# Performance work log

Measured on AMD Instinct MI355X. Metric: run time of the kernel, lower is better.

The kernel has to match this reference:

```python
import math
import jax, jax.numpy as jnp
from jax import lax


D_MODEL = 1024
BATCH = 4
SEQ = 4096
DEPTH = 1
DEC_BATCH = 4
DEC_SEQ = 8192

D_MIX = D_MODEL
D_HYENA = D_MIX // 2
D_RET = D_MIX - D_HYENA
HYENA_ORDER = 2
N_RET_HEADS = 4
RET_HEAD_DIM = D_RET // N_RET_HEADS
RET_CHUNK = 128
D_FF = 2816
FILT_EMB = 33
FILT_BANDS = (FILT_EMB - 1) // 2
FILT_HIDDEN = 64
ROPE_BASE = 10000.0
NORM_EPS = 1e-6
HYENA_TARGET = 1e-2
FAST_DECAY_PCT = 0.3
SLOW_DECAY_PCT = 1.5
D_IN = (HYENA_ORDER + 1) * D_HYENA + 4 * D_RET


def rmsnorm(x, g):
    xf = x.astype(jnp.float32)
    y = xf * lax.rsqrt(jnp.mean(xf * xf, axis=-1, keepdims=True) + NORM_EPS)
    return (y * g.astype(jnp.float32)).astype(x.dtype)


def swiglu(h, w1, w3, w2):
    return (jax.nn.silu(h @ w1) * (h @ w3)) @ w2


def short_conv(u, w, b):
    L = u.shape[1]
    up = jnp.pad(u, ((0, 0), (1, 1), (0, 0)))
    return up[:, :L] * w[0] + up[:, 1:L + 1] * w[1] + up[:, 2:] * w[2] + b


def hyena_filters(L, w1, b1, w2, b2, w3, b3, w4, freq):
    f32 = jnp.float32
    t = jnp.linspace(0.0, 1.0, L, dtype=f32)[:, None]
    w = 2.0 * math.pi * jnp.arange(L, dtype=f32)[:, None] / L
    fb = jnp.linspace(1e-4, FILT_BANDS - 1, FILT_BANDS, dtype=f32)[None, :]
    z = jnp.concatenate([t, jnp.cos(fb * w), -jnp.sin(fb * w)], axis=-1)
    fr = freq.astype(f32)
    h = jnp.sin(fr * (z @ w1.astype(f32) + b1.astype(f32)))
    h = jnp.sin(fr * (h @ w2.astype(f32) + b2.astype(f32)))
    h = jnp.sin(fr * (h @ w3.astype(f32) + b3.astype(f32)))
    h = h @ w4.astype(f32)
    min_decay = math.log(HYENA_TARGET) / SLOW_DECAY_PCT
    max_decay = math.log(HYENA_TARGET) / FAST_DECAY_PCT
    deltas = jnp.linspace(min_decay, max_decay, D_HYENA, dtype=f32)
    window = jnp.exp(-t * jnp.abs(deltas)[None, :])
    h = h.reshape(L, HYENA_ORDER, 2, D_HYENA) * window[:, None, None, :]
    h = h / jnp.sum(jnp.abs(h), axis=0, keepdims=True)
    return jnp.transpose(h, (1, 2, 0, 3))


def bidir_long_conv(z, hf, hb):
    L = z.shape[1]
    k = jnp.concatenate([hf, jnp.zeros((1, hf.shape[1]), hf.dtype), hb[1:][::-1]], axis=0)
    Z = jnp.fft.rfft(z, n=2 * L, axis=1)
    K = jnp.fft.rfft(k, n=2 * L, axis=0)
    return jnp.fft.irfft(Z * K[None], n=2 * L, axis=1)[:, :L]


def hyena_mixer(u, sw, sb, fw1, fb1, fw2, fb2, fw3, fb3, fw4, freq, bias):
    L = u.shape[1]
    u = short_conv(u, sw, sb).astype(jnp.float32)
    v = u[..., :D_HYENA]
    gates = (u[..., D_HYENA:2 * D_HYENA], u[..., 2 * D_HYENA:])
    hs = hyena_filters(L, fw1, fb1, fw2, fb2, fw3, fb3, fw4, freq)
    bias = bias.astype(jnp.float32)
    z = v
    for n in range(HYENA_ORDER):
        z = gates[n] * (bidir_long_conv(z, hs[n, 0], hs[n, 1]) + bias[n] * z)
    return z


def rotary(x):
    L, d = x.shape[2], x.shape[3]
    inv = 1.0 / (ROPE_BASE ** (jnp.arange(0, d, 2, dtype=jnp.float32) / d))
    ang = jnp.arange(L, dtype=jnp.float32)[:, None] * inv[None, :]
    c, s = jnp.cos(ang), jnp.sin(ang)
    x1, x2 = x[..., :d // 2], x[..., d // 2:]
    return jnp.concatenate([x1 * c - x2 * s, x1 * s + x2 * c], axis=-1)


def retention_one_dir(q, k, v, lg, inclusive):
    B, H, L, d = q.shape
    C = RET_CHUNK
    n = L // C
    idx = jnp.arange(C, dtype=jnp.float32)
    diff = idx[:, None] - idx[None, :]
    mask = (diff >= 0) if inclusive else (diff > 0)
    Dm = jnp.where(mask[None], jnp.exp(jnp.maximum(diff, 0.0)[None] * lg[:, None, None]), 0.0)
    qc = q.reshape(B, H, n, C, d)
    kc = k.reshape(B, H, n, C, d)
    vc = v.reshape(B, H, n, C, d)
    s = jnp.einsum('bhncd,bhnjd->bhncj', qc, kc) * Dm[None, :, None]
    intra = jnp.einsum('bhncj,bhnje->bhnce', s, vc)
    wk = jnp.exp((C - 1 - idx)[None, :] * lg[:, None])
    wq = jnp.exp((idx + 1)[None, :] * lg[:, None])
    gC = jnp.exp(C * lg)
    kw = kc * wk[None, :, None, :, None]
    xs = (jnp.moveaxis(kw, 2, 0), jnp.moveaxis(vc, 2, 0))

    def step(R, kv):
        kk, vv = kv
        Rn = R * gC[None, :, None, None] + jnp.einsum('bhcd,bhce->bhde', kk, vv)
        return Rn, R

    _, states = lax.scan(step, jnp.zeros((B, H, d, d), jnp.float32), xs)
    cross = jnp.einsum('bhncd,nbhde->bhnce', qc * wq[None, :, None, :, None], states)
    return (intra + cross).reshape(B, H, L, d)


def retention_mixer(u, lg_f, lg_b):
    B, L, _ = u.shape
    u = u.astype(jnp.float32)

    def heads(t):
        return t.reshape(B, L, N_RET_HEADS, RET_HEAD_DIM).transpose(0, 2, 1, 3)

    q = rotary(heads(u[..., :D_RET]))
    k = rotary(heads(u[..., D_RET:2 * D_RET])) * (RET_HEAD_DIM ** -0.5)
    v = heads(u[..., 2 * D_RET:3 * D_RET])
    g = u[..., 3 * D_RET:]
    lg_f = lg_f.astype(jnp.float32)
    lg_b = lg_b.astype(jnp.float32)
    o_f = retention_one_dir(q, k, v, lg_f, True)
    o_b = jnp.flip(retention_one_dir(jnp.flip(q, 2), jnp.flip(k, 2), jnp.flip(v, 2), lg_b, False), 2)
    o = o_f + o_b
    o = o * lax.rsqrt(jnp.mean(o * o, axis=-1, keepdims=True) + NORM_EPS)
    o = o.transpose(0, 2, 1, 3).reshape(B, L, D_RET)
    return jax.nn.silu(g) * o


def _layer(x, p):
    h = rmsnorm(x, p['ffn1_pre_g'])
    x = x + 0.5 * rmsnorm(swiglu(h, p['ffn1_w1'], p['ffn1_w3'], p['ffn1_w2']), p['ffn1_post_g'])
    h = rmsnorm(x, p['mix_pre_g'])
    u = h @ p['w_in']
    nh = (HYENA_ORDER + 1) * D_HYENA
    y_h = hyena_mixer(u[..., :nh], p['short_w'], p['short_b'], p['filt_w1'], p['filt_b1'],
                      p['filt_w2'], p['filt_b2'], p['filt_w3'], p['filt_b3'], p['filt_w4'],
                      p['filt_freq'], p['hyena_bias'])
    y_r = retention_mixer(u[..., nh:], p['ret_log_decay_f'], p['ret_log_decay_b'])
    y = jnp.concatenate([y_h, y_r], axis=-1).astype(x.dtype) @ p['w_out']
    x = x + rmsnorm(y, p['mix_post_g'])
    h = rmsnorm(x, p['ffn2_pre_g'])
    x = x + 0.5 * rmsnorm(swiglu(h, p['ffn2_w1'], p['ffn2_w3'], p['ffn2_w2']), p['ffn2_post_g'])
    return x


def setup_inputs(seed: int = 0) -> dict:
    key = jax.random.key(seed)
    ks = jax.random.split(key, 32)
    f32 = jnp.float32

    def nrm(k, shape, scale):
        return jax.random.normal(k, shape, f32) * scale

    def gain(k):
        return 1.0 + 0.02 * jax.random.normal(k, (DEPTH, D_MODEL), f32)

    base = jnp.log(1.0 - 2.0 ** (-5.0 - jnp.arange(N_RET_HEADS, dtype=f32)))
    return {
        'x_prompt': jax.random.normal(ks[0], (BATCH, SEQ, D_MODEL), f32),
        'x_sample': jax.random.normal(ks[1], (DEC_BATCH, DEC_SEQ, D_MODEL), f32),
        'ffn1_pre_g': gain(ks[2]),
        'ffn1_w1': nrm(ks[3], (DEPTH, D_MODEL, D_FF), D_MODEL ** -0.5),
        'ffn1_w3': nrm(ks[4], (DEPTH, D_MODEL, D_FF), D_MODEL ** -0.5),
        'ffn1_w2': nrm(ks[5], (DEPTH, D_FF, D_MODEL), D_FF ** -0.5),
        'ffn1_post_g': gain(ks[6]),
        'mix_pre_g': gain(ks[7]),
        'w_in': nrm(ks[8], (DEPTH, D_MODEL, D_IN), D_MODEL ** -0.5),
        'short_w': nrm(ks[9], (DEPTH, 3, (HYENA_ORDER + 1) * D_HYENA), 3 ** -0.5),
        'short_b': nrm(ks[10], (DEPTH, (HYENA_ORDER + 1) * D_HYENA), 0.02),
        'filt_w1': nrm(ks[11], (DEPTH, FILT_EMB, FILT_HIDDEN), FILT_EMB ** -0.5),
        'filt_b1': nrm(ks[12], (DEPTH, FILT_HIDDEN), 0.1),
        'filt_w2': nrm(ks[13], (DEPTH, FILT_HIDDEN, FILT_HIDDEN), FILT_HIDDEN ** -0.5),
        'filt_b2': nrm(ks[14], (DEPTH, FILT_HIDDEN), 0.1),
        'filt_w3': nrm(ks[15], (DEPTH, FILT_HIDDEN, FILT_HIDDEN), FILT_HIDDEN ** -0.5),
        'filt_b3': nrm(ks[16], (DEPTH, FILT_HIDDEN), 0.1),
        'filt_w4': nrm(ks[17], (DEPTH, FILT_HIDDEN, HYENA_ORDER * 2 * D_HYENA), FILT_HIDDEN ** -0.5),
        'filt_freq': 1.0 + 0.1 * jax.random.normal(ks[18], (DEPTH, FILT_HIDDEN), f32),
        'hyena_bias': nrm(ks[19], (DEPTH, HYENA_ORDER, D_HYENA), 0.1),
        'ret_log_decay_f': base[None, :] * (1.0 + 0.02 * jax.random.normal(ks[20], (DEPTH, N_RET_HEADS), f32)),
        'ret_log_decay_b': base[None, :] * (1.0 + 0.02 * jax.random.normal(ks[21], (DEPTH, N_RET_HEADS), f32)),
        'w_out': nrm(ks[22], (DEPTH, D_MIX, D_MODEL), D_MIX ** -0.5),
        'mix_post_g': gain(ks[23]),
        'ffn2_pre_g': gain(ks[24]),
        'ffn2_w1': nrm(ks[25], (DEPTH, D_MODEL, D_FF), D_MODEL ** -0.5),
        'ffn2_w3': nrm(ks[26], (DEPTH, D_MODEL, D_FF), D_MODEL ** -0.5),
        'ffn2_w2': nrm(ks[27], (DEPTH, D_FF, D_MODEL), D_FF ** -0.5),
        'ffn2_post_g': gain(ks[28]),
    }


def reference(x_prompt, x_sample, ffn1_pre_g, ffn1_w1, ffn1_w3, ffn1_w2, ffn1_post_g,
              mix_pre_g, w_in, short_w, short_b, filt_w1, filt_b1, filt_w2, filt_b2,
              filt_w3, filt_b3, filt_w4, filt_freq, hyena_bias, ret_log_decay_f,
              ret_log_decay_b, w_out, mix_post_g, ffn2_pre_g, ffn2_w1, ffn2_w3, ffn2_w2,
              ffn2_post_g):
    def run(x):
        for l in range(DEPTH):
            p = dict(ffn1_pre_g=ffn1_pre_g[l], ffn1_w1=ffn1_w1[l], ffn1_w3=ffn1_w3[l],
                     ffn1_w2=ffn1_w2[l], ffn1_post_g=ffn1_post_g[l], mix_pre_g=mix_pre_g[l],
                     w_in=w_in[l], short_w=short_w[l], short_b=short_b[l],
                     filt_w1=filt_w1[l], filt_b1=filt_b1[l], filt_w2=filt_w2[l],
                     filt_b2=filt_b2[l], filt_w3=filt_w3[l], filt_b3=filt_b3[l],
                     filt_w4=filt_w4[l], filt_freq=filt_freq[l], hyena_bias=hyena_bias[l],
                     ret_log_decay_f=ret_log_decay_f[l], ret_log_decay_b=ret_log_decay_b[l],
                     w_out=w_out[l], mix_post_g=mix_post_g[l], ffn2_pre_g=ffn2_pre_g[l],
                     ffn2_w1=ffn2_w1[l], ffn2_w3=ffn2_w3[l], ffn2_w2=ffn2_w2[l],
                     ffn2_post_g=ffn2_post_g[l])
            x = _layer(x, p)
        return x

    y_prompt = run(x_prompt)
    y_sample = run(x_sample)
    return (y_prompt, y_sample)
```

## Files before the change

### kernel.hip

```cpp
#include <hip/hip_runtime.h>
#include <hip/hip_fp16.h>
#include <hip/hip_cooperative_groups.h>
#include <cstdio>
namespace cg = cooperative_groups;

#define LAS __attribute__((address_space(3)))
typedef unsigned short bf16_t;
typedef short bf16x8 __attribute__((ext_vector_type(8)));
typedef float f32x4 __attribute__((ext_vector_type(4)));
typedef float v2f __attribute__((ext_vector_type(2)));
typedef unsigned u32x4 __attribute__((ext_vector_type(4)));
typedef unsigned u32x2 __attribute__((ext_vector_type(2)));

#ifndef EXTRA_SYNCS
#define EXTRA_SYNCS 0
#endif
#ifndef REP7
#define REP7 1
#endif
#ifndef REP5
#define REP5 1
#endif
#ifndef REP_TR
#define REP_TR 1
// ... 419 lines not shown
        else if (n < 2560) row = 2560 + perm_qk(n - 2048);
        else if (n < 3072) row = 1536 + (n - 2560);
        else row = 3072 + (n - 3072);
    }
    *(u32x4*)(dst + (size_t)row * dstld + k0 + kk8) = w;
    if (row2 >= 0) *(u32x4*)(dst + (size_t)row2 * dstld + k0 + kk8) = w;
    __syncthreads();
}

__device__ void phase0_transposes(const Params& p, LAS float* tile) {
    for (int t = blockIdx.x; t < 5376 * REP_TR; t += gridDim.x) {
        int r = t % 5376;
        if (r < 704) { transpose_tile(p.in[3], 2816, (r / 44) * 64, (r % 44) * 64, (bf16_t*)(p.ws + OFF_WUP1), 1024, 0, tile); continue; } r -= 704;
        if (r < 704) { transpose_tile(p.in[4], 2816, (r / 44) * 64, (r % 44) * 64, (bf16_t*)(p.ws + OFF_WUP1), 1024, 1, tile); continue; } r -= 704;
        if (r < 704) { transpose_tile(p.in[5], 1024, (r / 16) * 64, (r % 16) * 64, (bf16_t*)(p.ws + OFF_WDN1), 2816, 2, tile); continue; } r -= 704;
        if (r < 896) { transpose_tile(p.in[8], 3584, (r / 56) * 64, (r % 56) * 64, (bf16_t*)(p.ws + OFF_WIN), 1024, 3, tile); continue; } r -= 896;
        if (r < 256) { transpose_tile(p.in[22], 1024, (r / 16) * 64, (r % 16) * 64, (bf16_t*)(p.ws + OFF_WOUT), 1024, 2, tile); continue; } r -= 256;
        if (r < 704) { transpose_tile(p.in[25], 2816, (r / 44) * 64, (r % 44) * 64, (bf16_t*)(p.ws + OFF_WUP2), 1024, 0, tile); continue; } r -= 704;
        if (r < 704) { transpose_tile(p.in[26], 2816, (r / 44) * 64, (r % 44) * 64, (bf16_t*)(p.ws + OFF_WUP2), 1024, 1, tile); continue; } r -= 704;
        transpose_tile(p.in[27], 1024, (r / 16) * 64, (r % 16) * 64, (bf16_t*)(p.ws + OFF_WDN2), 2816, 2, tile);
    }
}

__device__ void phase0_rot(const Params& p) {
    v2f* rot = (v2f*)(p.ws + OFF_ROT);
    for (int i = blockIdx.x * 512 + threadIdx.x; i < 8192 * 64; i += gridDim.x * 512) {
        const int pos = i >> 6, f = i & 63;
        const float inv = 1.0f / powf(10000.0f, (float)(2 * f) / 128.0f);
        const float ang = (float)pos * inv;
        float s, c; sincosf(ang, &s, &c);
        v2f cs; cs.x = c; cs.y = s;
        rot[i] = cs;
    }
}

__device__ __forceinline__ const float* x_row(const Params& p, int r) { return r < T_P ? p.in[0] + (size_t)r * 1024 : p.in[1] + (size_t)(r - T_P) * 1024; }
__device__ __forceinline__ void load_bf_row(const char* base, int lane, float (&v)[16]) {
#pragma unroll
    for (int i = 0; i < 4; ++i) { const u32x2 w = *(const u32x2*)(base + (lane * 4 + 256 * i) * 2); v[4 * i] = bflo(w.x); v[4 * i + 1] = bfhi(w.x); v[4 * i + 2] = bflo(w.y); v[4 * i + 3] = bfhi(w.y); }
}
__device__ __forceinline__ void store_bf_row(char* base, int lane, const float (&v)[16]) {
#pragma unroll
    for (int i = 0; i < 4; ++i) { u32x2 w; w.x = pack_bf(v[4 * i], v[4 * i + 1]); w.y = pack_bf(v[4 * i + 2], v[4 * i + 3]); *(u32x2*)(base + (lane * 4 + 256 * i) * 2) = w; }
}
__device__ __forceinline__ void load_f_row(const float* base, int lane, float (&v)[16]) {
#pragma unroll
    for (int i = 0; i < 4; ++i) { const f32x4 w = *(const f32x4*)(base + lane * 4 + 256 * i); v[4 * i] = w[0]; v[4 * i + 1] = w[1]; v[4 * i + 2] = w[2]; v[4 * i + 3] = w[3]; }
}
__device__ __forceinline__ float row_rs(const float (&v)[16]) { float ss = 0.f;
#pragma unroll
    for (int i = 0; i < 16; ++i) ss += v[i] * v[i];
    ss = wave_sum(ss); return rsqrtf(ss * (1.0f / 1024.0f) + 1e-6f); }

template <int mode>
__device__ __forceinline__ void row_finish(char* slot, int lane, float (&x)[16], float (&f)[16], float (&d)[16], const float (&g0)[16], const float (&g1)[16]) {
    if (mode == 0) {
        const float rs = row_rs(x); float h[16];
#pragma unroll
        for (int i = 0; i < 16; ++i) h[i] = x[i] * rs * g0[i];
        store_bf_row(slot + 2048, lane, h);
    } else {
        const float rs = row_rs(f);
        const float sc = (mode == 2) ? 1.0f : 0.5f;
        if (mode == 3) {
#pragma unroll
            for (int i = 0; i < 4; ++i) { f32x4 w;
#pragma unroll
                for (int j = 0; j < 4; ++j) w[j] = x[4 * i + j] + d[4 * i + j] + sc * f[4 * i + j] * rs * g0[4 * i + j];
                *(f32x4*)(slot + (lane * 4 + 256 * i) * 4) = w; }
        } else {
            float xn[16];
#pragma unroll
            for (int i = 0; i < 16; ++i) { float bb = sc * f[i] * rs * g0[i]; if (mode == 2) bb += d[i]; d[i] = bb; xn[i] = x[i] + bb; }
            store_bf_row(slot, lane, d);
            const float rs2 = row_rs(xn); float h[16];
#pragma unroll
            for (int i = 0; i < 16; ++i) h[i] = xn[i] * rs2 * g1[i];
            store_bf_row(slot + 2048, lane, h);
        }
    }
}
template <int mode>
__device__ void row_phase(const Params& p, const float* g0p, const float* g1p, int rep = 1) {
    const int lane = threadIdx.x & 63, gw = blockIdx.x * 8 + (threadIdx.x >> 6), nw = gridDim.x * 8;
    float g0[16], g1[16];
    load_f_row(g0p, lane, g0);
    if (g1p) load_f_row(g1p, lane, g1); else load_f_row(g0p, lane, g1);
    const int total = T_ALL * rep;
    for (int rr = gw; rr < total; rr += 2 * nw) {
        const bool two = rr + nw < total;
        const int r0 = rr % T_ALL, r1 = two ? (rr + nw) % T_ALL : r0;
        char* slot0 = (char*)p.out + (size_t)r0 * 4096; char* slot1 = (char*)p.out + (size_t)r1 * 4096;
        float x0[16], f0[16], d0[16], x1[16], f1[16], d1[16];
        load_f_row(x_row(p, r0), lane, x0); load_f_row(x_row(p, r1), lane, x1);
        if (mode >= 1) { load_bf_row(slot0 + 2048, lane, f0); load_bf_row(slot1 + 2048, lane, f1); }
        if (mode >= 2) { load_bf_row(slot0, lane, d0); load_bf_row(slot1, lane, d1); }
        row_finish<mode>(slot0, lane, x0, f0, d0, g0, g1);
        if (two) row_finish<mode>(slot1, lane, x1, f1, d1, g0, g1);
    }
}

__device__ void filter_unit(const Params& p, int unit, LAS unsigned char* lds) {
    const int Lsel = unit >= 64 ? 1 : 0, L = Lsel ? 8192 : 4096, t0 = (Lsel ? unit - 64 : unit) * 64;
    LAS float* zs = (LAS float*)lds;
    LAS float* hA = zs + 64 * 33;
    LAS float* hB = hA + 64 * 65;
    LAS float* Ws = hB + 64 * 65;
    LAS bf16_t* h3b = (LAS bf16_t*)(Ws + 64 * 64);
    LAS bf16_t* w4t = h3b + 64 * 72;
    const int tid = threadIdx.x;
    const float* W1 = p.in[11]; const float* B1 = p.in[12]; const float* W2 = p.in[13]; const float* B2 = p.in[14];
    const float* W3 = p.in[15]; const float* B3 = p.in[16]; const float* W4 = p.in[17]; const float* FR = p.in[18];
    __syncthreads();
    if (tid < 64) {
        const int t = t0 + tid;
        zs[tid * 33] = (float)t / (float)(L - 1);
        const float w = 6.283185307179586f * (float)t / (float)L;
#pragma unroll 1
        for (int b = 0; b < 16; ++b) { const float fb = 1e-4f + (float)b * ((15.0f - 1e-4f) / 15.0f); const float a = fb * w; float s, c; sincosf(a, &s, &c);
            zs[tid * 33 + 1 + b] = c; zs[tid * 33 + 17 + b] = -s; }
    }
    for (int i = tid; i < 33 * 64; i += 512) Ws[i] = W1[i];
    __syncthreads();
    const int t = tid & 63, kg = tid >> 6;
#pragma unroll 1
    for (int layer = 0; layer < 3; ++layer) {
        const LAS float* hin = layer == 0 ? zs : (layer == 1 ? hA : hB);
        LAS float* hout = layer == 1 ? hB : hA;
        const int istr = layer == 0 ? 33 : 65, nin = layer == 0 ? 33 : 64;
        const float* Bp = layer == 0 ? B1 : (layer == 1 ? B2 : B3);
        float a[8];
#pragma unroll
        for (int i = 0; i < 8; ++i) a[i] = Bp[kg * 8 + i];
#pragma unroll 4
        for (int j = 0; j < nin; ++j) { const float hv = hin[t * istr + j];
            const f32x4 w0 = *(const LAS f32x4*)(Ws + j * 64 + kg * 8), w1 = *(const LAS f32x4*)(Ws + j * 64 + kg * 8 + 4);
            a[0] += hv * w0[0]; a[1] += hv * w0[1]; a[2] += hv * w0[2]; a[3] += hv * w0[3]; a[4] += hv * w1[0]; a[5] += hv * w1[1]; a[6] += hv * w1[2]; a[7] += hv * w1[3]; }
        __syncthreads();
        const float* Wn = layer == 0 ? W2 : W3;
        if (layer < 2) for (int i = tid; i < 64 * 64; i += 512) Ws[i] = Wn[i];
#pragma unroll
        for (int i = 0; i < 8; ++i) { const float hv = sinf(FR[kg * 8 + i] * a[i]); if (layer < 2) hout[t * 65 + kg * 8 + i] = hv; else h3b[t * 72 + kg * 8 + i] = f2bf(hv); }
        __syncthreads();
    }
    const int wid = tid >> 6, lane = tid & 63, lr = lane & 15, lq = lane >> 4;
    bf16x8 afr[4][2];
#pragma unroll
    for (int mt = 0; mt < 4; ++mt)
#pragma unroll
        for (int ks = 0; ks < 2; ++ks) afr[mt][ks] = *(const LAS bf16x8*)(h3b + (16 * mt + lr) * 72 + 32 * ks + lq * 8);
    __half* hraw = (__half*)(p.ws + OFF_HRAW) + (Lsel ? (size_t)2048 * 4096 : (size_t)0);
// ... 102 lines not shown
                        for (int j = 0; j < 16; ++j) v[j].x = __half2float(__ushort_as_half(stage[lt + j * S1]));
                        __syncthreads();
                        stage_conv_row<NT, L>(ct1 + (size_t)c * L, lt, w0, w1, w2, b, stage);
                        __syncthreads();
#pragma unroll
                        for (int j = 0; j < 16; ++j) v[j].y = __half2float(__ushort_as_half(stage[lt + j * S1]));
                    } else {
#pragma unroll
                        for (int j = 0; j < 16; ++j) { const float2 zf = __half22float2(__builtin_bit_cast(__half2, zp[j * NT + lt])); v[j].x = zf.x; v[j].y = zf.y; }
                    }
#pragma unroll
                    for (int j = 16; j < 32; ++j) { v[j].x = 0.f; v[j].y = 0.f; }
                }
                pass1_fwd<C>(v, lt, buf);
            }
            __syncthreads();
            pass2<C, false>(opaque_i(lt_in), buf);
            __syncthreads();
            if (st == 0) { pass3_filter<C>(opaque_i(lt_in), buf, ks, p.in[19][o * 512 + c]); __syncthreads(); continue; }
            pass3_fused<C>(opaque_i(lt_in), buf, ks);
            __syncthreads();
            pass2<C, true>(opaque_i(lt_in), buf);
            __syncthreads();
            {
                const int lt = opaque_i(lt_in);
                const int ch = (o == 0 ? 512 : 1024) + c;
                const float w0 = SW[ch], w1 = SW[1536 + ch], w2 = SW[3072 + ch], b = SB[ch];
                v2f v[32];
                pass1_inv<C>(v, lt, buf);
                float yx[16], yy[16];
#pragma unroll
                for (int n1 = 0; n1 < 16; ++n1) { const v2f y = v[brev_c(n1, 5)] * (1.0f / (float)N); yx[n1] = y.x; yy[n1] = y.y; }
                stage_conv_row<NT, L>(ct0 + (size_t)ch * L, lt, w0, w1, w2, b, stage);
                __syncthreads();
#pragma unroll
                for (int n1 = 0; n1 < 16; ++n1) yx[n1] *= __half2float(__ushort_as_half(stage[lt + n1 * S1]));
                __syncthreads();
                stage_conv_row<NT, L>(ct1 + (size_t)ch * L, lt, w0, w1, w2, b, stage);
                __syncthreads();
#pragma unroll
                for (int n1 = 0; n1 < 16; ++n1) yy[n1] *= __half2float(__ushort_as_half(stage[lt + n1 * S1]));
#pragma unroll
                for (int n1 = 0; n1 < 16; ++n1) { const int t = lt + n1 * S1;
                    if (o == 0) { zp[n1 * NT + lt] = __builtin_bit_cast(unsigned, __floats2half2_rn(yx[n1], yy[n1])); }
                    else if (do_store) { ctw[(size_t)rb0 * 2048 + (size_t)c * L + t] = f2bf(yx[n1]); ctw[(size_t)rb1 * 2048 + (size_t)c * L + t] = f2bf(yy[n1]); } }
            }
            __syncthreads();
        }
    }
}

__device__ __forceinline__ char* sbuf_addr(const Params& p, int unit, int e, int dp) { return (char*)p.out + ((size_t)unit * 32 + (e >> 2)) * 4096 + 2048 + (e & 3) * 512 + dp * 2; }

__device__ void ret_state_unit(const Params& p, int unit, LAS unsigned char* lds) {
    const int h = unit & 3, gc = unit >> 2, r0 = gc * 128; int rb, L; row_info(r0, rb, L); const int t0 = r0 - rb;
    const bf16_t* Kk = (const bf16_t*)(p.ws + OFF_K) + (size_t)r0 * 512 + h * 128;
    const bf16_t* vT = (const bf16_t*)(p.ws + OFF_CT) + (size_t)rb * 2048 + (size_t)(1536 + h * 128) * L + t0;
    const int tid = opaque_i(threadIdx.x), wid = tid >> 6, lane = tid & 63, lr = lane & 15, lq = lane >> 4;
    LAS unsigned char* lK = lds; LAS unsigned char* lV = lds + 34816;
    {
        u32x4 rk[4], rv[4];
#pragma unroll
        for (int i = 0; i < 4; ++i) { const int q = tid + i * 512, row = q >> 4, c16 = q & 15;
            const int jr = q & 127, dc = q >> 7;
            rk[i] = *(const u32x4*)(Kk + (size_t)jr * 512 + dc * 8); rv[i] = *(const u32x4*)(vT + (size_t)row * L + c16 * 8); }
#pragma unroll
        for (int i = 0; i < 4; ++i) { const int q = tid + i * 512, row = q >> 4, c16 = q & 15;
            const int jr = q & 127, dc = q >> 7;
            LAS unsigned short* kt = (LAS unsigned short*)(lK + (dc * 8) * 272 + jr * 2);
            kt[0 * 136] = (unsigned short)(rk[i].x & 0xffffu); kt[1 * 136] = (unsigned short)(rk[i].x >> 16);
            kt[2 * 136] = (unsigned short)(rk[i].y & 0xffffu); kt[3 * 136] = (unsigned short)(rk[i].y >> 16);
            kt[4 * 136] = (unsigned short)(rk[i].z & 0xffffu); kt[5 * 136] = (unsigned short)(rk[i].z >> 16);
            kt[6 * 136] = (unsigned short)(rk[i].w & 0xffffu); kt[7 * 136] = (unsigned short)(rk[i].w >> 16);
            *(LAS u32x4*)(lV + row * 272 + c16 * 16) = rv[i]; }
    }
    __syncthreads();
    const bool bwd = wid >= 4;
    const float lg = bwd ? p.in[21][h] : p.in[20][h];
    f32x4 acc[2][8];
#pragma unroll
    for (int a = 0; a < 2; ++a)
#pragma unroll
        for (int b = 0; b < 8; ++b) acc[a][b] = (f32x4){0.f, 0.f, 0.f, 0.f};
#pragma unroll
    for (int ks = 0; ks < 4; ++ks) {
        const int j0 = 32 * ks + lq * 8;
        float wk[8];
#pragma unroll
        for (int i = 0; i < 8; ++i) { const int j = j0 + i; wk[i] = __expf(lg * (float)(bwd ? j : 127 - j)); }
        bf16x8 a[2];
#pragma unroll
        for (int mt = 0; mt < 2; ++mt) { const int d = (32 * wid + 16 * mt + lr) & 127;
            const u32x4 raw = *(const LAS u32x4*)(lK + d * 272 + j0 * 2);
            u32x4 w;
            w.x = pack_bf(bflo(raw.x) * wk[0], bfhi(raw.x) * wk[1]); w.y = pack_bf(bflo(raw.y) * wk[2], bfhi(raw.y) * wk[3]);
            w.z = pack_bf(bflo(raw.z) * wk[4], bfhi(raw.z) * wk[5]); w.w = pack_bf(bflo(raw.w) * wk[6], bfhi(raw.w) * wk[7]);
            a[mt] = __builtin_bit_cast(bf16x8, w); }
#pragma unroll
        for (int nt = 0; nt < 8; ++nt) { const int e = 16 * nt + lr;
            const bf16x8 b = *(const LAS bf16x8*)(lV + e * 272 + j0 * 2);
#pragma unroll
            for (int mt = 0; mt < 2; ++mt) acc[mt][nt] = __builtin_amdgcn_mfma_f32_16x16x32_bf16(a[mt], b, acc[mt][nt], 0, 0, 0); }
        __builtin_amdgcn_sched_barrier(0);
    }
#pragma unroll
    for (int mt = 0; mt < 2; ++mt)
#pragma unroll
        for (int nt = 0; nt < 8; ++nt) { const int dp = 32 * wid + 16 * mt + lq * 4, e = 16 * nt + lr;
            u32x2 w; w.x = pack_bf(acc[mt][nt][0], acc[mt][nt][1]); w.y = pack_bf(acc[mt][nt][2], acc[mt][nt][3]);
            *(u32x2*)sbuf_addr(p, unit, e, dp) = w; }
    __syncthreads();
}

__device__ void ret_scan(const Params& p) {
#pragma unroll 1
    for (int gid = blockIdx.x * 512 + threadIdx.x; gid < 131072; gid += gridDim.x * 512) {
    const int dg = gid & 31, e = (gid >> 5) & 127, h = (gid >> 12) & 3, bb = gid >> 14;
    const bool bwd = dg >= 16;
    const float gC = __expf(128.0f * (bwd ? p.in[21][h] : p.in[20][h]));
    const int nc = bb < 4 ? 32 : 64, gc0 = row_base(bb) / 128;
    float run[8];
#pragma unroll
    for (int i = 0; i < 8; ++i) run[i] = 0.f;
#pragma unroll 1
    for (int it = 0; it < nc; it += 4) {
        u32x4 s[4]; char* ad[4];
#pragma unroll
        for (int q = 0; q < 4; ++q) { const int n = bwd ? (nc - 1 - it - q) : (it + q); ad[q] = sbuf_addr(p, (gc0 + n) * 4 + h, e, dg * 8); s[q] = *(const u32x4*)ad[q]; }
#pragma unroll
        for (int q = 0; q < 4; ++q) {
            u32x4 w; w.x = pack_bf(run[0], run[1]); w.y = pack_bf(run[2], run[3]); w.z = pack_bf(run[4], run[5]); w.w = pack_bf(run[6], run[7]);
            *(u32x4*)ad[q] = w;
            run[0] = gC * run[0] + bflo(s[q].x); run[1] = gC * run[1] + bfhi(s[q].x); run[2] = gC * run[2] + bflo(s[q].y); run[3] = gC * run[3] + bfhi(s[q].y);
            run[4] = gC * run[4] + bflo(s[q].z); run[5] = gC * run[5] + bfhi(s[q].z); run[6] = gC * run[6] + bflo(s[q].w); run[7] = gC * run[7] + bfhi(s[q].w);
        }
    }
    }
}

__device__ void ret_out_unit(const Params& p, int unit, LAS unsigned char* lds, bool do_store = true) {
    const int h = unit & 3, gc = unit >> 2, r0 = gc * 128; int rb, L; row_info(r0, rb, L); const int t0 = r0 - rb;
    bf16_t* Q = (bf16_t*)(p.ws + OFF_Q) + (size_t)r0 * 512 + h * 128;
    const bf16_t* Kk = (const bf16_t*)(p.ws + OFF_K) + (size_t)r0 * 512 + h * 128;
    const bf16_t* SG = (const bf16_t*)(p.ws + OFF_SG) + (size_t)r0 * 512 + h * 128;
    const bf16_t* vT = (const bf16_t*)(p.ws + OFF_CT) + (size_t)rb * 2048 + (size_t)(1536 + h * 128) * L + t0;
    const int tid = opaque_i(threadIdx.x), wid = tid >> 6, lane = tid & 63, lr = lane & 15, lq = lane >> 4;
    const float lgf = p.in[20][h], lgb = p.in[21][h];
    LAS unsigned char* lK = lds;
    LAS unsigned char* lV = lds + 34816;
    LAS unsigned char* lR = lds + 69632;
    bf16x8 qa[4];
    {
        u32x4 rr[8];
#pragma unroll
        for (int i = 0; i < 8; ++i) { const int q = tid + i * 512, row = q >> 5, c16 = q & 31; rr[i] = *(const u32x4*)sbuf_addr(p, unit, row, c16 * 8); }
#pragma unroll
        for (int i = 0; i < 8; ++i) { const int q = tid + i * 512, row = q >> 5, c16 = q & 31; *(LAS u32x4*)(lR + row * 528 + c16 * 16) = rr[i]; }
    }
    {
        u32x4 rk[4], rv[4];
#pragma unroll
        for (int i = 0; i < 4; ++i) { const int q = tid + i * 512, row = q >> 4, c16 = q & 15;
            rk[i] = *(const u32x4*)(Kk + (size_t)row * 512 + c16 * 8); rv[i] = *(const u32x4*)(vT + (size_t)row * L + c16 * 8); }
#pragma unroll
        for (int ks = 0; ks < 4; ++ks) qa[ks] = *(const bf16x8*)(Q + (size_t)(16 * wid + lr) * 512 + 32 * ks + lq * 8);
#pragma unroll
        for (int i = 0; i < 4; ++i) { const int q = tid + i * 512, row = q >> 4, c16 = q & 15;
            *(LAS u32x4*)(lK + row * 272 + c16 * 16) = rk[i]; *(LAS u32x4*)(lV + row * 272 + c16 * 16) = rv[i]; }
    }
    __syncthreads();
    f32x4 s[8];
#pragma unroll
    for (int nt = 0; nt < 8; ++nt) { s[nt] = (f32x4){0.f, 0.f, 0.f, 0.f};
#pragma unroll
        for (int ks = 0; ks < 4; ++ks) { const bf16x8 b = *(const LAS bf16x8*)(lK + (16 * nt + lr) * 272 + (32 * ks + lq * 8) * 2);
            s[nt] = __builtin_amdgcn_mfma_f32_16x16x32_bf16(qa[ks], b, s[nt], 0, 0, 0); }
        __builtin_amdgcn_sched_barrier(0); }
    __syncthreads();
    LAS bf16_t* Pw = (LAS bf16_t*)lK + wid * (16 * 136);
#pragma unroll
    for (int nt = 0; nt < 8; ++nt)
#pragma unroll
        for (int r = 0; r < 4; ++r) { const int i = 16 * wid + lq * 4 + r, j = 16 * nt + lr, diff = i - j;
// ... 124 lines not shown
            __builtin_amdgcn_fence(__ATOMIC_RELEASE, "agent");
            asm volatile("s_waitcnt vmcnt(0)" ::: "memory");
            const unsigned og = xb_add(&bar[XB_TOP], 1u);
            const unsigned tg = og / nx;
            if (og + 1u == (tg + 1u) * nx) xb_add(&bar[XB_TOPGEN], 1u);
            else XB_SPIN(xb_ld(&bar[XB_TOPGEN]) == tg, bar);
            __builtin_amdgcn_fence(__ATOMIC_ACQUIRE, "agent");
            xb_add(&bar[XB_XGEN(b.x)], 1u);
            asm volatile("s_waitcnt vmcnt(0)" ::: "memory");
        } else {
            XB_SPIN(xb_ld(&bar[XB_XGEN(b.x)]) == gen, bar);
            __builtin_amdgcn_fence(__ATOMIC_ACQUIRE, "agent");
            asm volatile("s_waitcnt vmcnt(0)" ::: "memory");
        }
    }
    __syncthreads();
}


__device__ __attribute__((noinline)) void xcd_barrier_call(unsigned* bar, unsigned x, volatile LAS unsigned* st) { XcdBarrier b; b.bar = bar; b.x = x; b.st = st; xcd_barrier(b); }

typedef FftCfg<32, 32, 16, 512> CfgBig;
typedef FftCfg<32, 16, 16, 256> CfgSmall;

#define PHASE_SYNC() do { if (ph_hi - ph_lo > 1) xcd_barrier_call(xb.bar, xb.x, xb.st); } while (0)
#ifndef HY_REP
#define HY_REP 1
#endif
#ifndef DUP_MASK
#define DUP_MASK 0
#endif
#ifndef PHASE_MASK
#define PHASE_MASK 0x1fff
#endif
#define RUN(ph) (((PHASE_MASK >> (ph)) & 1) && ph_lo <= (ph) && (ph) < ph_hi)

__global__ void __launch_bounds__(512, 2) hybrid_forward(Params p) {
    cg::grid_group grid = cg::this_grid();
    extern __shared__ __attribute__((aligned(16))) unsigned char smem[];
    LAS unsigned char* lds = (LAS unsigned char*)smem;
    const int ph_lo = p.ph_lo, ph_hi = p.ph_hi;
    const int tid = threadIdx.x;
    bf16_t* slotB = (bf16_t*)((char*)p.out + 2048);
    pg8::StaticOrder S;
    volatile LAS unsigned* xb_words = (volatile LAS unsigned*)(lds + SMEM_BYTES);
    if (tid < 4) xb_words[tid] = 0u;
    __syncthreads();
    XcdBarrier xb = xcd_barrier_post((unsigned*)(p.ws + OFF_BAR), xb_words);

    if (RUN(0)) { auto phf = [&]() {
        phase0_transposes(p, (LAS float*)lds);
        phase0_rot(p);
        for (int u = blockIdx.x; u < 192 * REP_FILT; u += gridDim.x) filter_unit(p, u % 192, lds);
        row_phase<0>(p, p.in[2], nullptr, REP_ROW0);
    }; phf(); if ((DUP_MASK >> 0) & 1) phf(); }
    if (ph_lo < 1 && ph_hi > 1) grid.sync();
    if (RUN(1)) { auto phf = [&]() {
        pg8::Gemm g{slotB, (const bf16_t*)(p.ws + OFF_WUP1), T_ALL, 5632, 1024, 2048, 1024, 1 << 30, 0l};
        S.init(g.M, g.N, gridDim.x, blockIdx.x);
        pg8::gemm_phase(lds, g, S, pg8::EpiSwiglu{(bf16_t*)(p.ws + OFF_G), 2816});
    }; phf(); if ((DUP_MASK >> 1) & 1) phf(); }
    if (ph_lo < 2 && ph_hi > 2) PHASE_SYNC();
    if (RUN(2)) { auto phf = [&]() {
        pg8::Gemm g{(const bf16_t*)(p.ws + OFF_G), (const bf16_t*)(p.ws + OFF_WDN1), T_ALL, 1024, 2816, 2816, 2816, 1 << 30, 0l};
        S.init(g.M, g.N, gridDim.x, blockIdx.x);
        pg8::gemm_phase(lds, g, S, pg8::EpiBf16{slotB, 2048});
    }; phf(); if ((DUP_MASK >> 2) & 1) phf(); }
    if (ph_lo < 3 && ph_hi > 3) { PHASE_SYNC();
#pragma unroll 1
        for (int rep = 0; rep < EXTRA_SYNCS; ++rep) xcd_barrier_call(xb.bar, xb.x, xb.st); }
    if (RUN(3)) { auto phf = [&]() { row_phase<1>(p, p.in[6], p.in[7]); }; phf(); if ((DUP_MASK >> 3) & 1) phf(); }
    if (ph_lo < 4 && ph_hi > 4) PHASE_SYNC();
    if (RUN(4)) { auto phf = [&]() {
        {
            pg8::Gemm g{(const bf16_t*)(p.ws + OFF_WIN), slotB, 2048, T_ALL, 1024, 1024, 2048, 1 << 30, 0l};
            S.init(g.M, g.N, gridDim.x, blockIdx.x);
            pg8::gemm_phase(lds, g, S, pg8::EpiCT{(bf16_t*)(p.ws + OFF_CT)});
        }
        {
            pg8::Gemm g{slotB, (const bf16_t*)(p.ws + OFF_WIN) + (size_t)2048 * 1024, T_ALL, 1536, 1024, 2048, 1024, 1 << 30, 0l};
            S.init(g.M, g.N, gridDim.x, (blockIdx.x + gridDim.x / 2) % gridDim.x);
            pg8::gemm_phase(lds, g, S, pg8::EpiQKG{(bf16_t*)(p.ws + OFF_Q), (bf16_t*)(p.ws + OFF_K), (bf16_t*)(p.ws + OFF_SG), (const v2f*)(p.ws + OFF_ROT)});
        }
    }; phf(); if ((DUP_MASK >> 4) & 1) phf(); }
    if (ph_lo < 5 && ph_hi > 5) PHASE_SYNC();
    if (RUN(5)) { auto phf = [&]() { for (int u = blockIdx.x; u < 1536 * REP5; u += gridDim.x) ret_state_unit(p, u % 1536, lds); }; phf(); if ((DUP_MASK >> 5) & 1) phf(); }
    if (ph_lo < 6 && ph_hi > 6) PHASE_SYNC();
    int rep6 = 0;
    if (RUN(6)) { auto phf = [&]() {
        if (rep6++ == 0) ret_scan(p);
        LAS v2f* buf = (LAS v2f*)lds; LAS float* red = (LAS float*)(lds + FFT_BYTES); LAS unsigned short* stg = (LAS unsigned short*)(lds + FFT_BYTES + 1024);
        unsigned* zscr = (unsigned*)(p.ws + WS_END) + (size_t)blockIdx.x * 16384;
        unsigned* kscr = (unsigned*)(p.ws + OFF_WUP1) + (size_t)blockIdx.x * 16384;
        for (int u = blockIdx.x; u < 512 * HY_REP; u += gridDim.x) hyena_channel<CfgBig>(p, buf, red, stg, kscr, zscr, tid, 1, u & 511, u >= 512 * (HY_REP - 1));
        for (int u = blockIdx.x; u < 256 * HY_REP; u += gridDim.x) { const int hb = tid >> 8; hyena_channel<CfgSmall>(p, buf + hb * CfgSmall::PHYS, red + hb * 32, stg + hb * 4096, kscr + hb * 8192, zscr + hb * 8192, tid & 255, 0, (u & 255) * 2 + hb, u >= 256 * (HY_REP - 1)); }
    }; phf(); if ((DUP_MASK >> 6) & 1) phf(); }
    if (ph_lo < 7 && ph_hi > 7) PHASE_SYNC();
    if (RUN(7)) { auto phf = [&]() { for (int u = blockIdx.x; u < 1536 * REP7; u += gridDim.x) ret_out_unit(p, u % 1536, lds, u >= 1536 * (REP7 - 1));
        for (int u = blockIdx.x; u < 1536; u += gridDim.x) yh_transpose_tile(p, u, (LAS bf16_t*)lds); }; phf(); if ((DUP_MASK >> 7) & 1) phf(); }
    if (ph_lo < 8 && ph_hi > 8) PHASE_SYNC();
    if (RUN(8)) { auto phf = [&]() {
        pg8::Gemm g{(const bf16_t*)(p.ws + OFF_KT), (const bf16_t*)(p.ws + OFF_WOUT), T_ALL, 1024, 1024, 512, 1024, 8, (long)OFF_Q - (long)OFF_KT - 8 * 128};
        S.init(g.M, g.N, gridDim.x, blockIdx.x);
        pg8::gemm_phase(lds, g, S, pg8::EpiBf16{slotB, 2048});
    }; phf(); if ((DUP_MASK >> 8) & 1) phf(); }
    if (ph_lo < 9 && ph_hi > 9) PHASE_SYNC();
    if (RUN(9)) { auto phf = [&]() { row_phase<2>(p, p.in[23], p.in[24]); }; phf(); if ((DUP_MASK >> 9) & 1) phf(); }
    if (ph_lo < 10 && ph_hi > 10) PHASE_SYNC();
    if (RUN(10)) { auto phf = [&]() {
        pg8::Gemm g{slotB, (const bf16_t*)(p.ws + OFF_WUP2), T_ALL, 5632, 1024, 2048, 1024, 1 << 30, 0l};
        S.init(g.M, g.N, gridDim.x, blockIdx.x);
        pg8::gemm_phase(lds, g, S, pg8::EpiSwiglu{(bf16_t*)(p.ws + OFF_G), 2816});
    }; phf(); if ((DUP_MASK >> 10) & 1) phf(); }
    if (ph_lo < 11 && ph_hi > 11) PHASE_SYNC();
    if (RUN(11)) { auto phf = [&]() {
        pg8::Gemm g{(const bf16_t*)(p.ws + OFF_G), (const bf16_t*)(p.ws + OFF_WDN2), T_ALL, 1024, 2816, 2816, 2816, 1 << 30, 0l};
        S.init(g.M, g.N, gridDim.x, blockIdx.x);
        pg8::gemm_phase(lds, g, S, pg8::EpiBf16{slotB, 2048});
    }; phf(); if ((DUP_MASK >> 11) & 1) phf(); }
    if (ph_lo < 12 && ph_hi > 12) PHASE_SYNC();
    if (RUN(12)) { auto phf = [&]() { row_phase<3>(p, p.in[28], nullptr); }; phf(); if ((DUP_MASK >> 12) & 1) phf(); }
}

#ifndef MULTI_LAUNCH
#define MULTI_LAUNCH 0
#endif
extern "C" void kernel_launch(void* const* d_in, const int* in_sizes, int n_in, void* d_out, int out_size, void* d_ws, size_t ws_size, hipStream_t stream) {
    static int grid_blocks = 0;
    if (!grid_blocks) {
        hipFuncSetAttribute((const void*)hybrid_forward, hipFuncAttributeMaxDynamicSharedMemorySize, SMEM_BYTES + 16);
        int dev = 0, cus = 0, per_cu = 0;
        hipGetDevice(&dev);
        hipDeviceGetAttribute(&cus, hipDeviceAttributeMultiprocessorCount, dev);
        hipOccupancyMaxActiveBlocksPerMultiprocessor(&per_cu, hybrid_forward, 512, SMEM_BYTES + 16);
        grid_blocks = cus * per_cu;
        if (grid_blocks <= 0 || grid_blocks > 256) grid_blocks = 256;
    }
    Params p{};
    for (int i = 0; i < 29; ++i) p.in[i] = (const float*)d_in[i];
    p.out = (float*)d_out; p.ws = (char*)d_ws;
#if MULTI_LAUNCH
    for (int ph = 0; ph < 13; ++ph) { p.ph_lo = ph; p.ph_hi = ph + 1; hipLaunchKernelGGL(hybrid_forward, dim3(256), dim3(512), 0, stream, p); }
#else
    p.ph_lo = 0; p.ph_hi = 13;
    hipMemsetAsync((char*)d_ws + OFF_BAR, 0, XCD_BAR_WORDS * 4, stream);
    void* args[] = {&p};
    hipError_t e = hipLaunchCooperativeKernel((void*)hybrid_forward, dim3(grid_blocks), dim3(512), args, SMEM_BYTES + 16, stream);
    if (e != hipSuccess) fprintf(stderr, "cooperative launch failed: %s\n", hipGetErrorString(e));
#endif
}
```

Measured before the change: 2.899 ms.

## Prefetch next retention-state unit during MFMA, widen scan batch, simplify row phase

```diff
diff --git a/kernel.hip b/kernel.hip
--- a/kernel.hip
+++ b/kernel.hip
@@ -495,51 +495,43 @@
     for (int i = 0; i < 16; ++i) ss += v[i] * v[i];
     ss = wave_sum(ss); return rsqrtf(ss * (1.0f / 1024.0f) + 1e-6f); }
 
-template <int mode>
-__device__ __forceinline__ void row_finish(char* slot, int lane, float (&x)[16], float (&f)[16], float (&d)[16], const float (&g0)[16], const float (&g1)[16]) {
-    if (mode == 0) {
-        const float rs = row_rs(x); float h[16];
-#pragma unroll
-        for (int i = 0; i < 16; ++i) h[i] = x[i] * rs * g0[i];
-        store_bf_row(slot + 2048, lane, h);
-    } else {
-        const float rs = row_rs(f);
-        const float sc = (mode == 2) ? 1.0f : 0.5f;
-        if (mode == 3) {
-#pragma unroll
-            for (int i = 0; i < 4; ++i) { f32x4 w;
-#pragma unroll
-                for (int j = 0; j < 4; ++j) w[j] = x[4 * i + j] + d[4 * i + j] + sc * f[4 * i + j] * rs * g0[4 * i + j];
-                *(f32x4*)(slot + (lane * 4 + 256 * i) * 4) = w; }
-        } else {
-            float xn[16];
-#pragma unroll
-            for (int i = 0; i < 16; ++i) { float bb = sc * f[i] * rs * g0[i]; if (mode == 2) bb += d[i]; d[i] = bb; xn[i] = x[i] + bb; }
-            store_bf_row(slot, lane, d);
-            const float rs2 = row_rs(xn); float h[16];
-#pragma unroll
-            for (int i = 0; i < 16; ++i) h[i] = xn[i] * rs2 * g1[i];
-            store_bf_row(slot + 2048, lane, h);
-        }
-    }
-}
-template <int mode>
-__device__ void row_phase(const Params& p, const float* g0p, const float* g1p, int rep = 1) {
+__device__ void row_phase(const Params& p, int mode, const float* g0p, const float* g1p, int rep = 1) {
     const int lane = threadIdx.x & 63, gw = blockIdx.x * 8 + (threadIdx.x >> 6), nw = gridDim.x * 8;
     float g0[16], g1[16];
     load_f_row(g0p, lane, g0);
-    if (g1p) load_f_row(g1p, lane, g1); else load_f_row(g0p, lane, g1);
-    const int total = T_ALL * rep;
-    for (int rr = gw; rr < total; rr += 2 * nw) {
-        const bool two = rr + nw < total;
-        const int r0 = rr % T_ALL, r1 = two ? (rr + nw) % T_ALL : r0;
-        char* slot0 = (char*)p.out + (size_t)r0 * 4096; char* slot1 = (char*)p.out + (size_t)r1 * 4096;
-        float x0[16], f0[16], d0[16], x1[16], f1[16], d1[16];
-        load_f_row(x_row(p, r0), lane, x0); load_f_row(x_row(p, r1), lane, x1);
-        if (mode >= 1) { load_bf_row(slot0 + 2048, lane, f0); load_bf_row(slot1 + 2048, lane, f1); }
-        if (mode >= 2) { load_bf_row(slot0, lane, d0); load_bf_row(slot1, lane, d1); }
-        row_finish<mode>(slot0, lane, x0, f0, d0, g0, g1);
-        if (two) row_finish<mode>(slot1, lane, x1, f1, d1, g0, g1);
+    if (g1p) load_f_row(g1p, lane, g1);
+    for (int rr = gw; rr < T_ALL * rep; rr += nw) {
+        const int r = rr % T_ALL;
+        char* slot = (char*)p.out + (size_t)r * 4096;
+        float x[16]; load_f_row(x_row(p, r), lane, x);
+        if (mode == 0) {
+            const float rs = row_rs(x); float h[16];
+#pragma unroll
+            for (int i = 0; i < 16; ++i) h[i] = x[i] * rs * g0[i];
+            store_bf_row(slot + 2048, lane, h);
+        } else {
+            float f[16]; load_bf_row(slot + 2048, lane, f);
+            const float rs = row_rs(f);
+            float d[16];
+            if (mode >= 2) load_bf_row(slot, lane, d);
+            const float sc = (mode == 2) ? 1.0f : 0.5f;
+            if (mode == 3) {
+#pragma unroll
+                for (int i = 0; i < 4; ++i) { f32x4 w;
+#pragma unroll
+                    for (int j = 0; j < 4; ++j) w[j] = x[4 * i + j] + d[4 * i + j] + sc * f[4 * i + j] * rs * g0[4 * i + j];
+                    *(f32x4*)(slot + (lane * 4 + 256 * i) * 4) = w; }
+            } else {
+                float xn[16];
+#pragma unroll
+                for (int i = 0; i < 16; ++i) { float b = sc * f[i] * rs * g0[i]; if (mode == 2) b += d[i]; d[i] = b; xn[i] = x[i] + b; }
+                store_bf_row(slot, lane, d);
+                const float rs2 = row_rs(xn); float h[16];
+#pragma unroll
+                for (int i = 0; i < 16; ++i) h[i] = xn[i] * rs2 * g1[i];
+                store_bf_row(slot + 2048, lane, h);
+            }
+        }
     }
 }
 
@@ -748,64 +740,74 @@
 
 __device__ __forceinline__ char* sbuf_addr(const Params& p, int unit, int e, int dp) { return (char*)p.out + ((size_t)unit * 32 + (e >> 2)) * 4096 + 2048 + (e & 3) * 512 + dp * 2; }
 
-__device__ void ret_state_unit(const Params& p, int unit, LAS unsigned char* lds) {
+__device__ __forceinline__ void rs_load(const Params& p, int unit, int tid, u32x4 (&rk)[4], u32x4 (&rv)[4]) {
     const int h = unit & 3, gc = unit >> 2, r0 = gc * 128; int rb, L; row_info(r0, rb, L); const int t0 = r0 - rb;
     const bf16_t* Kk = (const bf16_t*)(p.ws + OFF_K) + (size_t)r0 * 512 + h * 128;
     const bf16_t* vT = (const bf16_t*)(p.ws + OFF_CT) + (size_t)rb * 2048 + (size_t)(1536 + h * 128) * L + t0;
-    const int tid = opaque_i(threadIdx.x), wid = tid >> 6, lane = tid & 63, lr = lane & 15, lq = lane >> 4;
+#pragma unroll
+    for (int i = 0; i < 4; ++i) { const int q = tid + i * 512, row = q >> 4, c16 = q & 15, jr = q & 127, dc = q >> 7;
+        rk[i] = *(const u32x4*)(Kk + (size_t)jr * 512 + dc * 8); rv[i] = *(const u32x4*)(vT + (size_t)row * L + c16 * 8); }
+}
+__device__ void ret_state_phase(const Params& p, LAS unsigned char* lds, int total) {
+    int u = blockIdx.x;
+    if (u >= total) return;
     LAS unsigned char* lK = lds; LAS unsigned char* lV = lds + 34816;
-    {
-        u32x4 rk[4], rv[4];
-#pragma unroll
-        for (int i = 0; i < 4; ++i) { const int q = tid + i * 512, row = q >> 4, c16 = q & 15;
-            const int jr = q & 127, dc = q >> 7;
-            rk[i] = *(const u32x4*)(Kk + (size_t)jr * 512 + dc * 8); rv[i] = *(const u32x4*)(vT + (size_t)row * L + c16 * 8); }
-#pragma unroll
-        for (int i = 0; i < 4; ++i) { const int q = tid + i * 512, row = q >> 4, c16 = q & 15;
-            const int jr = q & 127, dc = q >> 7;
+    u32x4 rk[4], rv[4];
+    rs_load(p, u % 1536, opaque_i(threadIdx.x), rk, rv);
+#pragma unroll 1
+    for (;;) {
+        const int unit = u % 1536;
+        const int tid = opaque_i(threadIdx.x), wid = tid >> 6, lane = tid & 63, lr = lane & 15, lq = lane >> 4;
+#pragma unroll
+        for (int i = 0; i < 4; ++i) { const int q = tid + i * 512, row = q >> 4, c16 = q & 15, jr = q & 127, dc = q >> 7;
             LAS unsigned short* kt = (LAS unsigned short*)(lK + (dc * 8) * 272 + jr * 2);
             kt[0 * 136] = (unsigned short)(rk[i].x & 0xffffu); kt[1 * 136] = (unsigned short)(rk[i].x >> 16);
             kt[2 * 136] = (unsigned short)(rk[i].y & 0xffffu); kt[3 * 136] = (unsigned short)(rk[i].y >> 16);
             kt[4 * 136] = (unsigned short)(rk[i].z & 0xffffu); kt[5 * 136] = (unsigned short)(rk[i].z >> 16);
             kt[6 * 136] = (unsigned short)(rk[i].w & 0xffffu); kt[7 * 136] = (unsigned short)(rk[i].w >> 16);
             *(LAS u32x4*)(lV + row * 272 + c16 * 16) = rv[i]; }
-    }
-    __syncthreads();
-    const bool bwd = wid >= 4;
-    const float lg = bwd ? p.in[21][h] : p.in[20][h];
-    f32x4 acc[2][8];
-#pragma unroll
-    for (int a = 0; a < 2; ++a)
-#pragma unroll
-        for (int b = 0; b < 8; ++b) acc[a][b] = (f32x4){0.f, 0.f, 0.f, 0.f};
-#pragma unroll
-    for (int ks = 0; ks < 4; ++ks) {
-        const int j0 = 32 * ks + lq * 8;
-        float wk[8];
-#pragma unroll
-        for (int i = 0; i < 8; ++i) { const int j = j0 + i; wk[i] = __expf(lg * (float)(bwd ? j : 127 - j)); }
-        bf16x8 a[2];
-#pragma unroll
-        for (int mt = 0; mt < 2; ++mt) { const int d = (32 * wid + 16 * mt + lr) & 127;
-            const u32x4 raw = *(const LAS u32x4*)(lK + d * 272 + j0 * 2);
-            u32x4 w;
-            w.x = pack_bf(bflo(raw.x) * wk[0], bfhi(raw.x) * wk[1]); w.y = pack_bf(bflo(raw.y) * wk[2], bfhi(raw.y) * wk[3]);
-            w.z = pack_bf(bflo(raw.z) * wk[4], bfhi(raw.z) * wk[5]); w.w = pack_bf(bflo(raw.w) * wk[6], bfhi(raw.w) * wk[7]);
-            a[mt] = __builtin_bit_cast(bf16x8, w); }
-#pragma unroll
-        for (int nt = 0; nt < 8; ++nt) { const int e = 16 * nt + lr;
-            const bf16x8 b = *(const LAS bf16x8*)(lV + e * 272 + j0 * 2);
-#pragma unroll
-            for (int mt = 0; mt < 2; ++mt) acc[mt][nt] = __builtin_amdgcn_mfma_f32_16x16x32_bf16(a[mt], b, acc[mt][nt], 0, 0, 0); }
-        __builtin_amdgcn_sched_barrier(0);
-    }
-#pragma unroll
-    for (int mt = 0; mt < 2; ++mt)
-#pragma unroll
-        for (int nt = 0; nt < 8; ++nt) { const int dp = 32 * wid + 16 * mt + lq * 4, e = 16 * nt + lr;
-            u32x2 w; w.x = pack_bf(acc[mt][nt][0], acc[mt][nt][1]); w.y = pack_bf(acc[mt][nt][2], acc[mt][nt][3]);
-            *(u32x2*)sbuf_addr(p, unit, e, dp) = w; }
-    __syncthreads();
+        __syncthreads();
+        const int un = u + gridDim.x; const bool has = un < total;
+        if (has) rs_load(p, un % 1536, tid, rk, rv);
+        const int h = unit & 3;
+        const bool bwd = wid >= 4;
+        const float lg = bwd ? p.in[21][h] : p.in[20][h];
+        f32x4 acc[2][8];
+#pragma unroll
+        for (int a = 0; a < 2; ++a)
+#pragma unroll
+            for (int b = 0; b < 8; ++b) acc[a][b] = (f32x4){0.f, 0.f, 0.f, 0.f};
+#pragma unroll
+        for (int ks = 0; ks < 4; ++ks) {
+            const int j0 = 32 * ks + lq * 8;
+            float wk[8];
+#pragma unroll
+            for (int i = 0; i < 8; ++i) { const int j = j0 + i; wk[i] = __expf(lg * (float)(bwd ? j : 127 - j)); }
+            bf16x8 a[2];
+#pragma unroll
+            for (int mt = 0; mt < 2; ++mt) { const int d = (32 * wid + 16 * mt + lr) & 127;
+                const u32x4 raw = *(const LAS u32x4*)(lK + d * 272 + j0 * 2);
+                u32x4 w;
+                w.x = pack_bf(bflo(raw.x) * wk[0], bfhi(raw.x) * wk[1]); w.y = pack_bf(bflo(raw.y) * wk[2], bfhi(raw.y) * wk[3]);
+                w.z = pack_bf(bflo(raw.z) * wk[4], bfhi(raw.z) * wk[5]); w.w = pack_bf(bflo(raw.w) * wk[6], bfhi(raw.w) * wk[7]);
+                a[mt] = __builtin_bit_cast(bf16x8, w); }
+#pragma unroll
+            for (int nt = 0; nt < 8; ++nt) { const int e = 16 * nt + lr;
+                const bf16x8 b = *(const LAS bf16x8*)(lV + e * 272 + j0 * 2);
+#pragma unroll
+                for (int mt = 0; mt < 2; ++mt) acc[mt][nt] = __builtin_amdgcn_mfma_f32_16x16x32_bf16(a[mt], b, acc[mt][nt], 0, 0, 0); }
+            __builtin_amdgcn_sched_barrier(0);
+        }
+#pragma unroll
+        for (int mt = 0; mt < 2; ++mt)
+#pragma unroll
+            for (int nt = 0; nt < 8; ++nt) { const int dp = 32 * wid + 16 * mt + lq * 4, e = 16 * nt + lr;
+                u32x2 w; w.x = pack_bf(acc[mt][nt][0], acc[mt][nt][1]); w.y = pack_bf(acc[mt][nt][2], acc[mt][nt][3]);
+                *(u32x2*)sbuf_addr(p, unit, e, dp) = w; }
+        __syncthreads();
+        if (!has) break;
+        u = un;
+    }
 }
 
 __device__ void ret_scan(const Params& p) {
@@ -819,12 +821,12 @@
 #pragma unroll
     for (int i = 0; i < 8; ++i) run[i] = 0.f;
 #pragma unroll 1
-    for (int it = 0; it < nc; it += 4) {
-        u32x4 s[4]; char* ad[4];
-#pragma unroll
-        for (int q = 0; q < 4; ++q) { const int n = bwd ? (nc - 1 - it - q) : (it + q); ad[q] = sbuf_addr(p, (gc0 + n) * 4 + h, e, dg * 8); s[q] = *(const u32x4*)ad[q]; }
-#pragma unroll
-        for (int q = 0; q < 4; ++q) {
+    for (int it = 0; it < nc; it += 8) {
+        u32x4 s[8]; char* ad[8];
+#pragma unroll
+        for (int q = 0; q < 8; ++q) { const int n = bwd ? (nc - 1 - it - q) : (it + q); ad[q] = sbuf_addr(p, (gc0 + n) * 4 + h, e, dg * 8); s[q] = *(const u32x4*)ad[q]; }
+#pragma unroll
+        for (int q = 0; q < 8; ++q) {
             u32x4 w; w.x = pack_bf(run[0], run[1]); w.y = pack_bf(run[2], run[3]); w.z = pack_bf(run[4], run[5]); w.w = pack_bf(run[6], run[7]);
             *(u32x4*)ad[q] = w;
             run[0] = gC * run[0] + bflo(s[q].x); run[1] = gC * run[1] + bfhi(s[q].x); run[2] = gC * run[2] + bflo(s[q].y); run[3] = gC * run[3] + bfhi(s[q].y);
@@ -1055,7 +1057,7 @@
         phase0_transposes(p, (LAS float*)lds);
         phase0_rot(p);
         for (int u = blockIdx.x; u < 192 * REP_FILT; u += gridDim.x) filter_unit(p, u % 192, lds);
-        row_phase<0>(p, p.in[2], nullptr, REP_ROW0);
+        row_phase(p, 0, p.in[2], nullptr, REP_ROW0);
     }; phf(); if ((DUP_MASK >> 0) & 1) phf(); }
     if (ph_lo < 1 && ph_hi > 1) grid.sync();
     if (RUN(1)) { auto phf = [&]() {
@@ -1072,7 +1074,7 @@
     if (ph_lo < 3 && ph_hi > 3) { PHASE_SYNC();
 #pragma unroll 1
         for (int rep = 0; rep < EXTRA_SYNCS; ++rep) xcd_barrier_call(xb.bar, xb.x, xb.st); }
-    if (RUN(3)) { auto phf = [&]() { row_phase<1>(p, p.in[6], p.in[7]); }; phf(); if ((DUP_MASK >> 3) & 1) phf(); }
+    if (RUN(3)) { auto phf = [&]() { row_phase(p, 1, p.in[6], p.in[7]); }; phf(); if ((DUP_MASK >> 3) & 1) phf(); }
     if (ph_lo < 4 && ph_hi > 4) PHASE_SYNC();
     if (RUN(4)) { auto phf = [&]() {
         {
@@ -1087,7 +1089,7 @@
         }
     }; phf(); if ((DUP_MASK >> 4) & 1) phf(); }
     if (ph_lo < 5 && ph_hi > 5) PHASE_SYNC();
-    if (RUN(5)) { auto phf = [&]() { for (int u = blockIdx.x; u < 1536 * REP5; u += gridDim.x) ret_state_unit(p, u % 1536, lds); }; phf(); if ((DUP_MASK >> 5) & 1) phf(); }
+    if (RUN(5)) { auto phf = [&]() { ret_state_phase(p, lds, 1536 * REP5); }; phf(); if ((DUP_MASK >> 5) & 1) phf(); }
     if (ph_lo < 6 && ph_hi > 6) PHASE_SYNC();
     int rep6 = 0;
     if (RUN(6)) { auto phf = [&]() {
@@ -1108,7 +1110,7 @@
         pg8::gemm_phase(lds, g, S, pg8::EpiBf16{slotB, 2048});
     }; phf(); if ((DUP_MASK >> 8) & 1) phf(); }
     if (ph_lo < 9 && ph_hi > 9) PHASE_SYNC();
-    if (RUN(9)) { auto phf = [&]() { row_phase<2>(p, p.in[23], p.in[24]); }; phf(); if ((DUP_MASK >> 9) & 1) phf(); }
+    if (RUN(9)) { auto phf = [&]() { row_phase(p, 2, p.in[23], p.in[24]); }; phf(); if ((DUP_MASK >> 9) & 1) phf(); }
     if (ph_lo < 10 && ph_hi > 10) PHASE_SYNC();
     if (RUN(10)) { auto phf = [&]() {
         pg8::Gemm g{slotB, (const bf16_t*)(p.ws + OFF_WUP2), T_ALL, 5632, 1024, 2048, 1024, 1 << 30, 0l};
@@ -1122,7 +1124,7 @@
         pg8::gemm_phase(lds, g, S, pg8::EpiBf16{slotB, 2048});
     }; phf(); if ((DUP_MASK >> 11) & 1) phf(); }
     if (ph_lo < 12 && ph_hi > 12) PHASE_SYNC();
-    if (RUN(12)) { auto phf = [&]() { row_phase<3>(p, p.in[28], nullptr); }; phf(); if ((DUP_MASK >> 12) & 1) phf(); }
+    if (RUN(12)) { auto phf = [&]() { row_phase(p, 3, p.in[28], nullptr); }; phf(); if ((DUP_MASK >> 12) & 1) phf(); }
 }
 
 #ifndef MULTI_LAUNCH
```

After: 2.888 ms. Within noise of the previous version (-0.4%).
